# Kernel tuning notes

Measured on AMD Instinct MI355X. Metric: run time of the kernel, lower is better.

The kernel has to match this reference:

```python
import jax
import jax.numpy as jnp
from jax import lax

D_MODEL = 1024
BATCH = 16
SEQ = 256
DEPTH = 2
DEC_BATCH = 2
DEC_SEQ = 2048
PAST_LEN = 256

GRID_W = 64
HEAD_DIM = 64
NA_HEADS = 6
NA_WIN_ROWS = 8
NA_WIN_COLS = 16
ML_HEADS = 4
ML_CHUNK = 64
GQA_HEADS = 6
GQA_KV_HEADS = 2
Q_BLOCK = 128
ROPE_THETA = 10000.0
N_EXPERTS = 16
EC_CAPACITY = 2
EXPERT_HIDDEN = 2816
NORM_EPS = 1e-6
NA_W = NA_HEADS * HEAD_DIM
ML_W = ML_HEADS * HEAD_DIM
GQA_W = GQA_HEADS * HEAD_DIM
GQA_KV_W = GQA_KV_HEADS * HEAD_DIM
MIX_W = NA_W + ML_W + GQA_W
N_GATES = 4 * ML_HEADS
PROJ_SIZES = (NA_W, NA_W, NA_W, ML_W, ML_W, ML_W, ML_W, N_GATES, GQA_W, GQA_KV_W, GQA_KV_W)
PROJ_W = 3 * NA_W + 4 * ML_W + N_GATES + GQA_W + 2 * GQA_KV_W
DEEPNORM_ALPHA = (2 * DEPTH) ** 0.25
DEEPNORM_BETA = (8 * DEPTH) ** -0.25
ATTN_SCALE = HEAD_DIM ** -0.5
F32 = jnp.float32


def layer_norm(x, g, b):
    xf = x.astype(F32)
    mu = jnp.mean(xf, -1, keepdims=True)
    var = jnp.mean(jnp.square(xf - mu), -1, keepdims=True)
    return ((xf - mu) * lax.rsqrt(var + NORM_EPS) * g + b).astype(x.dtype)


def rms_norm(x, g):
    xf = x.astype(F32)
    return (xf * lax.rsqrt(jnp.mean(xf * xf, -1, keepdims=True) + NORM_EPS) * g).astype(x.dtype)


def adaln_modulation(cond, ada_w, ada_b):
    m = jax.nn.silu(cond) @ ada_w + ada_b
    return jnp.split(m, 6, axis=-1)


def modulate(x, shift, scale):
    return x * (1.0 + scale[:, None, :]) + shift[:, None, :]


def heads(a):
    return a.reshape(*a.shape[:-1], a.shape[-1] // HEAD_DIM, HEAD_DIM)


def split_projection(z):
    parts, start = [], 0
    for size in PROJ_SIZES:
        parts.append(z[..., start:start + size])
        start += size
    return parts


def axial_rope(n_tokens):
    t = jnp.arange(n_tokens)
    row = (t // GRID_W).astype(F32)
    col = (t % GRID_W).astype(F32)
    half = HEAD_DIM // 2
    inv = ROPE_THETA ** (-jnp.arange(0, half, 2, dtype=F32) / half)
    ang_r = row[:, None] * inv
    ang_c = col[:, None] * inv
    ang = jnp.concatenate([ang_r, ang_r, ang_c, ang_c], -1)
    return jnp.cos(ang), jnp.sin(ang)


def rotate_half(x):
    x1, x2 = jnp.split(x, 2, -1)
    return jnp.concatenate([-x2, x1], -1)


def apply_axial_rope(x, cos, sin):
    xf = x.astype(F32)
    xr, xc = jnp.split(xf, 2, -1)
    rot = jnp.concatenate([rotate_half(xr), rotate_half(xc)], -1)
    return (xf * cos[:, None, :] + rot * sin[:, None, :]).astype(x.dtype)


def dense_attention(q, k, v):
    B, S, Hq, d = q.shape
    Hk = k.shape[2]
    qg = q.reshape(B, S, Hk, Hq // Hk, d)
    s = jnp.einsum('bqhgd,bkhd->bhgqk', qg, k).astype(F32) * ATTN_SCALE
    p = jax.nn.softmax(s, -1).astype(v.dtype)
    o = jnp.einsum('bhgqk,bkhd->bqhgd', p, v)
    return o.reshape(B, S, Hq * d)


def neighbourhood_attention(q, k, v, rpb, ctx_k, ctx_v):
    B, L, H, d = q.shape
    rows = L // GRID_W
    kr = min(NA_WIN_ROWS, rows)
    kc = NA_WIN_COLS
    r = jnp.arange(rows)
    row_start = jnp.clip(r - kr // 2, 0, rows - kr)
    row_idx = row_start[:, None] + jnp.arange(kr)
    cq = jnp.arange(GRID_W)
    col_start = jnp.clip(cq - kc // 2, 0, GRID_W - kc)
    ck = jnp.arange(GRID_W)
    in_win = (ck[None, :] >= col_start[:, None]) & (ck[None, :] < col_start[:, None] + kc)
    dr = row_idx - r[:, None]
    dc = jnp.clip(ck[None, :] - cq[:, None], -(kc - 1), kc - 1)
    bias = rpb[:, dr[:, None, :, None] + NA_WIN_ROWS - 1, dc[None, :, None, :] + NA_WIN_COLS - 1]
    bias = jnp.transpose(bias, (1, 2, 0, 3, 4)).astype(F32)
    qg = q.reshape(B, rows, GRID_W, H, d)
    kg = k.reshape(B, rows, GRID_W, H, d)[:, row_idx]
    vg = v.reshape(B, rows, GRID_W, H, d)[:, row_idx]
    s_loc = jnp.einsum('brwhd,brjkhd->brwhjk', qg, kg).astype(F32) * ATTN_SCALE + bias[None]
    s_loc = jnp.where(in_win[None, None, :, None, None, :], s_loc, -jnp.inf)
    s_ctx = jnp.einsum('brwhd,bphd->brwhp', qg, ctx_k).astype(F32) * ATTN_SCALE
    n_loc = kr * GRID_W
    s = jnp.concatenate([s_loc.reshape(B, rows, GRID_W, H, n_loc), s_ctx], -1)
    p = jax.nn.softmax(s, -1).astype(v.dtype)
    p_loc = p[..., :n_loc].reshape(B, rows, GRID_W, H, kr, GRID_W)
    p_ctx = p[..., n_loc:]
    o = jnp.einsum('brwhjk,brjkhd->brwhd', p_loc, vg) + jnp.einsum('brwhp,bphd->brwhd', p_ctx, ctx_v)
    return o.reshape(B, L, H * d)


def gqa_latent(q, k, v, ctx_k, ctx_v):
    B, L, Hq, d = q.shape
    Hk = k.shape[2]
    keys = jnp.concatenate([ctx_k, k], 1)
    vals = jnp.concatenate([ctx_v, v], 1)
    qb = q.reshape(B, L // Q_BLOCK, Q_BLOCK, Hk, Hq // Hk, d).transpose(1, 0, 2, 3, 4, 5)

    def block(qi):
        s = jnp.einsum('bqhgd,bkhd->bhgqk', qi, keys).astype(F32) * ATTN_SCALE
        p = jax.nn.softmax(s, -1).astype(vals.dtype)
        return jnp.einsum('bhgqk,bkhd->bqhgd', p, vals)

    o = lax.map(block, qb)
    return o.transpose(1, 0, 2, 3, 4, 5).reshape(B, L, Hq * d)


def mlstm_chunked(q, k, v, log_i, log_f, c0, n0, m0):
    B, H, L, d = q.shape
    T = ML_CHUNK
    nc = L // T

    def to_chunks(a):
        return jnp.moveaxis(a.reshape(B, H, nc, T, *a.shape[3:]), 2, 0)

    xs = tuple(to_chunks(a) for a in (q, k, v, log_i, log_f))
    causal = jnp.tril(jnp.ones((T, T), bool))

    def step(carry, inp):
        c, n, m = carry
        qc, kc, vc, ic, fc = inp
        b = jnp.cumsum(fc, -1)
        dmat = b[..., :, None] - b[..., None, :] + ic[..., None, :]
        dmat = jnp.where(causal, dmat, -jnp.inf)
        m_inter = b + m[..., None]
        m_j = jnp.maximum(m_inter, jnp.max(dmat, -1))
        w = jnp.exp(dmat - m_j[..., None])
        decay = jnp.exp(m_inter - m_j)
        qk = jnp.einsum('bhjd,bhsd->bhjs', qc, kc) * w
        num = decay[..., None] * jnp.einsum('bhjk,bhkv->bhjv', qc, c) + jnp.einsum('bhjs,bhsv->bhjv', qk, vc)
        den = decay * jnp.einsum('bhjk,bhk->bhj', qc, n) + jnp.sum(qk, -1)
        h = num / jnp.maximum(jnp.abs(den), jnp.exp(-m_j))[..., None]
        b_last = b[..., -1]
        g = b_last[..., None] - b + ic
        m_new = jnp.maximum(b_last + m, jnp.max(g, -1))
        ws = jnp.exp(g - m_new[..., None])
        d_last = jnp.exp(b_last + m - m_new)
        c_new = d_last[..., None, None] * c + jnp.einsum('bhs,bhsk,bhsv->bhkv', ws, kc, vc)
        n_new = d_last[..., None] * n + jnp.einsum('bhs,bhsk->bhk', ws, kc)
        return (c_new, n_new, m_new), h

    (c, n, m), h = lax.scan(step, (c0, n0, m0), xs)
    h = jnp.moveaxis(h, 0, 2).reshape(B, H, L, d)
    return h, c, n, m


def mlstm_mix(ml, norm_g, c0, n0, m0):
    q, k, v, o, g = ml
    gi_f, gf_f, gi_b, gf_b = [jnp.swapaxes(a, 1, 2) for a in jnp.split(g.astype(F32), 4, -1)]
    c0, n0, m0 = c0.astype(F32), n0.astype(F32), m0.astype(F32)
    h_f, cf, nf, mf = mlstm_chunked(q, k, v, gi_f, jax.nn.log_sigmoid(gf_f), c0[:, 0], n0[:, 0], m0[:, 0])
    flip = lambda a: jnp.flip(a, 2)
    h_b, cb, nb, mb = mlstm_chunked(flip(q), flip(k), flip(v), flip(gi_b), jax.nn.log_sigmoid(flip(gf_b)),
                                    c0[:, 1], n0[:, 1], m0[:, 1])
    h = h_f + flip(h_b)
    mu = jnp.mean(h, -1, keepdims=True)
    var = jnp.mean(jnp.square(h - mu), -1, keepdims=True)
    h = (h - mu) * lax.rsqrt(var + NORM_EPS)
    B, H, L, d = h.shape
    h = jnp.swapaxes(h, 1, 2).reshape(B, L, H * d) * norm_g
    out = (h * jax.nn.sigmoid(o.astype(F32))).astype(o.dtype)
    return out, (jnp.stack([cf, cb], 1), jnp.stack([nf, nb], 1), jnp.stack([mf, mb], 1))


def mixer_inputs(h, w_in, b_gate, qk_norm_g):
    z = h @ w_in
    na_q, na_k, na_v, ml_q, ml_k, ml_v, ml_o, ml_g, gq_q, gq_k, gq_v = split_projection(z)
    to_bhld = lambda a: jnp.swapaxes(heads(a), 1, 2).astype(F32)
    na = (heads(na_q), heads(na_k), heads(na_v))
    ml = (to_bhld(ml_q), to_bhld(ml_k) * ATTN_SCALE, to_bhld(ml_v), ml_o, ml_g + b_gate)
    gq = (rms_norm(heads(gq_q), qk_norm_g[0]), rms_norm(heads(gq_k), qk_norm_g[1]), heads(gq_v))
    return na, ml, gq


def context_mixers(h, w_in, b_gate, qk_norm_g, ml_norm_g):
    na, ml, gq = mixer_inputs(h, w_in, b_gate, qk_norm_g)
    B = h.shape[0]
    zc = jnp.zeros((B, 2, ML_HEADS, HEAD_DIM, HEAD_DIM), F32)
    zn = jnp.zeros((B, 2, ML_HEADS, HEAD_DIM), F32)
    zm = jnp.zeros((B, 2, ML_HEADS), F32)
    out_a = dense_attention(*na)
    out_b, (sc, sn, sm) = mlstm_mix(ml, ml_norm_g, zc, zn, zm)
    out_c = dense_attention(*gq)
    mixed = jnp.concatenate([out_a, out_b, out_c], -1)
    return mixed, (na[1], na[2], gq[1], gq[2], sc, sn, sm)


def latent_mixers(h, w_in, b_gate, qk_norm_g, ml_norm_g, rpb, ck_a, cv_a, ck_c, cv_c, sc, sn, sm):
    na, ml, gq = mixer_inputs(h, w_in, b_gate, qk_norm_g)
    out_a = neighbourhood_attention(na[0], na[1], na[2], rpb, ck_a, cv_a)
    out_b, _ = mlstm_mix(ml, ml_norm_g, sc, sn, sm)
    cos, sin = axial_rope(h.shape[1])
    out_c = gqa_latent(apply_axial_rope(gq[0], cos, sin), apply_axial_rope(gq[1], cos, sin), gq[2], ck_c, cv_c)
    return jnp.concatenate([out_a, out_b, out_c], -1)


def expert_choice_ffn(x, router_w, w_gate, w_up, w_down):
    n = x.shape[0]
    cap = EC_CAPACITY * n // N_EXPERTS
    aff = jax.nn.softmax((x @ router_w).astype(F32), -1)
    g, idx = lax.top_k(aff.T, cap)
    xe = x[idx]
    hid = jax.nn.silu(jnp.einsum('ecd,edf->ecf', xe, w_gate)) * jnp.einsum('ecd,edf->ecf', xe, w_up)
# ... rest of the reference not shown
```

## Files before the change

kernel.hip:

```cpp
#ifndef EMU
#include <hip/hip_runtime.h>
#define DEV __device__ __forceinline__
#else
#define DEV static inline __attribute__((always_inline))
#endif
#include <stdint.h>
#include <stddef.h>

#ifndef CFG_D
#define CFG_D 1024
#define CFG_BATCH 16
#define CFG_SEQ 256
#define CFG_DEC_BATCH 2
#define CFG_DEC_SEQ 2048
#define CFG_PAST 256
#define CFG_EH 2816
#endif
constexpr int D = CFG_D, BATCH = CFG_BATCH, SEQ = CFG_SEQ, DEC_BATCH = CFG_DEC_BATCH, DEC_SEQ = CFG_DEC_SEQ, PAST = CFG_PAST, EH = CFG_EH;
constexpr int DEPTH = 2, HD = 64, NAH = 6, MLH = 4, GQH = 6, GQKV = 2, NEXP = 16, GRIDW = 64;
constexpr int NP = BATCH * SEQ, NS = DEC_BATCH * DEC_SEQ, NT = NP + NS, NCOND = 1 + DEC_BATCH;
constexpr int PROJ_W = 2832, MIXW = 1024;
constexpr int CAP_P = SEQ / 8, CAP_S = DEC_SEQ / 8, SLOTS = BATCH * CAP_P + DEC_BATCH * CAP_S;
constexpr int ROWS = DEC_SEQ / GRIDW, KR = ROWS < 8 ? ROWS : 8, KC = 16;
constexpr int NCH_P = SEQ / 64, NCH_S = DEC_SEQ / 64;
// ... 79 lines not shown
#else
    return __builtin_bit_cast(bf16_t, (__bf16)f);
#endif
}
DEV unsigned pack2(float a, float b) {
#ifdef EMU
    return (unsigned)f2bf(a) | ((unsigned)f2bf(b) << 16);
#else
    typedef __bf16 b2 __attribute__((ext_vector_type(2))); b2 r; r[0] = (__bf16)a; r[1] = (__bf16)b; return __builtin_bit_cast(unsigned, r);
#endif
}
DEV float fexp(float x) {
#ifdef EMU
    return expf(x);
#else
    return __expf(x);
#endif
}
DEV float fexp2(float x) {
#ifdef EMU
    return exp2f(x);
#else
    return __builtin_amdgcn_exp2f(x);
#endif
}
DEV float frcp(float x) {
#ifdef EMU
    return 1.f / x;
#else
    return __builtin_amdgcn_rcpf(x);
#endif
}
DEV float sigmoidf_(float x) { return frcp(1.f + fexp(-x)); }
DEV float siluf_(float x) { return x * frcp(1.f + fexp(-x)); }
DEV float flog(float x) {
#ifdef EMU
    return logf(x);
#else
    return __logf(x);
#endif
}
DEV float frsqrt(float x) {
#ifdef EMU
    return 1.f / sqrtf(x);
#else
    return __builtin_amdgcn_rsqf(x);
#endif
}
DEV float logsigmoidf_(float x) { return fminf(x, 0.f) - flog(1.f + fexp(-fabsf(x))); }
DEV f16v mfma32(s8v a, s8v b, f16v c) {
#ifdef EMU
    return emu_mfma_32x32x16_bf16(a, b, c);
#else
    typedef __bf16 bf8 __attribute__((ext_vector_type(8)));
    return __builtin_amdgcn_mfma_f32_32x32x16_bf16(__builtin_bit_cast(bf8, a), __builtin_bit_cast(bf8, b), c, 0, 0, 0);
#endif
}
DEV s4v lds_tr16(const void* p) {
#ifdef EMU
    return emu_ds_read_tr16_b64(p);
#else
    typedef s4v __attribute__((address_space(3))) * lp;
    return __builtin_amdgcn_ds_read_tr16_b64_v4i16((lp)(p));
#endif
}
#ifdef EMU
DEV float wave_sum(float v) { for (int m = 32; m >= 1; m >>= 1) v += __shfl_xor(v, m); return v; }
#else
template <int CTRL, int RM> DEV float dpp_f(float v) { return __builtin_bit_cast(float, __builtin_amdgcn_update_dpp(0, __builtin_bit_cast(int, v), CTRL, RM, 0xF, false)); }
DEV float wave_sum(float v) {
    v += dpp_f<0xB1, 0xF>(v); v += dpp_f<0x4E, 0xF>(v); v += dpp_f<0x141, 0xF>(v); v += dpp_f<0x140, 0xF>(v);
    v += dpp_f<0x142, 0xA>(v); v += dpp_f<0x143, 0xC>(v);
    return __builtin_bit_cast(float, __builtin_amdgcn_readlane(__builtin_bit_cast(int, v), 63));
}
#endif
DEV float wave_max(float v) { for (int m = 32; m >= 1; m >>= 1) v = fmaxf(v, __shfl_xor(v, m)); return v; }
DEV f16v f16zero() { f16v z; for (int i = 0; i < 16; ++i) z[i] = 0.f; return z; }

#ifdef EMU
#define VGPR_PIN(x) do {} while (0)
#define SGPR_PIN(x) do {} while (0)
#define SCHED_FENCE() do {} while (0)
#define CFENCE() do {} while (0)
#else
#define SCHED_FENCE() __builtin_amdgcn_sched_barrier(0)
#define SGPR_PIN(x) asm volatile("" : "+s"(x))
#define VGPR_PIN(x) asm volatile("" : "+v"(x))
#define CFENCE() asm volatile("" ::: "memory")
#endif
#ifdef EMU
DEV int get_tid() { return (int)threadIdx.x; }
#else
DEV int get_tid() { int t = threadIdx.x; asm volatile("" : "+v"(t)); return t; }
#endif
struct UnitIter { int i, end, step; };
DEV UnitIter unit_iter(int NU) {
    const int G = (int)gridDim.x, b = (int)blockIdx.x;
    UnitIter it;
#ifndef XCD_MODE
#define XCD_MODE 0
#endif
    if ((G & 7) == 0 && (NU & 7) == 0) { const int W = G >> 3, x = XCD_MODE ? b / W : b & 7, j = XCD_MODE ? b % W : b >> 3, C = NU >> 3; it.i = x * C + j; it.end = (x + 1) * C; it.step = W; }
    else { it.i = b; it.end = NU; it.step = G; }
    return it;
}
DEV int tok_cond(int t) { return t < NP ? 0 : 1 + (t - NP) / DEC_SEQ; }

#ifndef EMU
#define XB_TMO      128
#define XB_XCNT(j)  (256  + 64 * (j))
#define XB_XSUB(j)  (1280 + 64 * (j))
#define XB_XGEN(j)  (2304 + 64 * (j))
#define XB_TOP      3328
#define XB_TOPGEN   3392
#define XCD_BAR_WORDS 3456
#define XB_SPIN_CAP (1u << 20)
#define LAS __attribute__((address_space(3)))
__device__ __forceinline__ unsigned xb_ld(unsigned* p)              { return __hip_atomic_load(p, __ATOMIC_RELAXED, __HIP_MEMORY_SCOPE_AGENT); }
__device__ __forceinline__ unsigned xb_add(unsigned* p, unsigned v) { return __hip_atomic_fetch_add(p, v, __ATOMIC_RELAXED, __HIP_MEMORY_SCOPE_AGENT); }
__device__ __forceinline__ unsigned xb_xcc_id() { return (unsigned)__builtin_amdgcn_s_getreg((3 << 11) | 20) & 0xFu; }
#define XB_SPIN(cond, bar) do { unsigned _sp = 0; while (cond) { __builtin_amdgcn_s_sleep(1); \
    if ((++_sp & 255u) == 0u) { if (xb_ld(&(bar)[XB_TMO])) break; if (_sp > XB_SPIN_CAP) { atomicAdd(&(bar)[XB_TMO], 1u); break; } } } } while (0)
struct XcdBarrier { unsigned* bar; unsigned x; volatile LAS unsigned* st; };
__device__ __forceinline__ XcdBarrier xcd_barrier_post(unsigned* bar, volatile LAS unsigned* st) {
    XcdBarrier b; b.bar = bar; b.x = xb_xcc_id(); b.st = st;
    if (threadIdx.x == 0) (void)xb_add(&bar[XB_XCNT(b.x)], 1u);
    return b;
}
__device__ __forceinline__ void xcd_barrier_complete(unsigned* bar, unsigned x, unsigned& nloc, unsigned& nx) {
    const unsigned G = gridDim.x * gridDim.y * gridDim.z;
    unsigned sum, cnt, mine, sp = 0u;
    for (;;) {
        sum = 0u; cnt = 0u; mine = 0u;
#pragma unroll
        for (unsigned j = 0; j < 16; ++j) { const unsigned c = xb_ld(&bar[XB_XCNT(j)]); sum += c; cnt += (c > 0u) ? 1u : 0u; mine = (j == x) ? c : mine; }
        if (sum == G) break;
        __builtin_amdgcn_s_sleep(1);
        if ((++sp & 255u) == 0u) { if (xb_ld(&bar[XB_TMO])) break; if (sp > XB_SPIN_CAP) { atomicAdd(&bar[XB_TMO], 1u); break; } }
    }
    nloc = mine > 0u ? mine : 1u; nx = cnt > 0u ? cnt : 1u;
}
__device__ __forceinline__ void xcd_barrier(const XcdBarrier& b) {
    asm volatile("s_waitcnt vmcnt(0)" ::: "memory");
    __syncthreads();
    if (threadIdx.x == 0) {
        unsigned* bar = b.bar;
        __builtin_amdgcn_s_waitcnt(0);
        unsigned nloc = b.st[0], nx = b.st[1];
        if (nloc == 0u) { xcd_barrier_complete(bar, b.x, nloc, nx); b.st[0] = nloc; b.st[1] = nx; }
        const unsigned old = xb_add(&bar[XB_XSUB(b.x)], 1u);
        const unsigned gen = old / nloc;
        if (old + 1u == (gen + 1u) * nloc) {
            __builtin_amdgcn_fence(__ATOMIC_RELEASE, "agent");
            asm volatile("s_waitcnt vmcnt(0)" ::: "memory");
            const unsigned og = xb_add(&bar[XB_TOP], 1u);
            const unsigned tg = og / nx;
            if (og + 1u == (tg + 1u) * nx) xb_add(&bar[XB_TOPGEN], 1u);
            else XB_SPIN(xb_ld(&bar[XB_TOPGEN]) == tg, bar);
            __builtin_amdgcn_fence(__ATOMIC_ACQUIRE, "agent");
            xb_add(&bar[XB_XGEN(b.x)], 1u);
            asm volatile("s_waitcnt vmcnt(0)" ::: "memory");
        } else {
            XB_SPIN(xb_ld(&bar[XB_XGEN(b.x)]) == gen, bar);
            __builtin_amdgcn_fence(__ATOMIC_ACQUIRE, "agent");
            asm volatile("s_waitcnt vmcnt(0)" ::: "memory");
        }
    }
    __syncthreads();
}
#endif
constexpr int QUEUE_WORD0 = 4096;

constexpr int LROW = 144;
constexpr int GEMM_AS = 256 * LROW;
constexpr int GEMM_BS = 64 * (256 * 2 + 64);
constexpr int SMEM_XB = 2 * GEMM_AS + 2 * GEMM_BS;
constexpr int SMEM_AUX = SMEM_XB + 64;
constexpr int SMEM_BYTES = SMEM_AUX + 2048;

#ifdef EMU
struct BufRsrc { const char* base; };
DEV BufRsrc make_rsrc(const void* p) { BufRsrc r; r.base = (const char*)p; return r; }
DEV float buf_load_f32(BufRsrc r, unsigned voff, unsigned soff) { return *(const float*)(r.base + voff + soff); }
DEV u4v buf_load_b128(BufRsrc r, unsigned voff, unsigned soff) { return *(const u4v*)(r.base + voff + soff); }
#else
typedef __amdgpu_buffer_rsrc_t BufRsrc;
DEV BufRsrc make_rsrc(const void* p) { return __builtin_amdgcn_make_buffer_rsrc((void*)p, 0, 0x7fffffff, 0x00020000); }
DEV float buf_load_f32(BufRsrc r, unsigned voff, unsigned soff) { return __builtin_bit_cast(float, __builtin_amdgcn_raw_buffer_load_b32(r, voff, soff, 0)); }
DEV u4v buf_load_b128(BufRsrc r, unsigned voff, unsigned soff) { return __builtin_amdgcn_raw_buffer_load_b128(r, voff, soff, 0); }
#endif
#ifdef EMU
#define WAVE_SYNC() do { (void)__shfl(0, 0); } while (0)
#else
#define WAVE_SYNC() asm volatile("s_waitcnt lgkmcnt(0)" ::: "memory")
#endif
DEV char* wave_stage_ptr(char* smem, int wave) { return smem + (wave < 4 ? GEMM_AS + wave * 9216 : 2 * GEMM_AS + GEMM_BS + (wave - 4) * 9216); }
DEV void stage64_write_bf16(char* stg, int tt, const f16v& v0, const f16v& v1, int l31, int h) {
    char* row = stg + (tt * 32 + l31) * LROW;
#pragma unroll
    for (int ft = 0; ft < 2; ++ft) {
        const f16v& v = ft ? v1 : v0;
#pragma unroll
        for (int g = 0; g < 4; ++g) { u2v pk; pk[0] = pack2(v[4 * g], v[4 * g + 1]); pk[1] = pack2(v[4 * g + 2], v[4 * g + 3]); *(u2v*)(row + (ft * 32 + 8 * g + 4 * h) * 2) = pk; }
    }
}
DEV void stage64_write4(char* stg, int row, int col, float a, float b, float c, float d) {
    u2v pk; pk[0] = pack2(a, b); pk[1] = pack2(c, d); *(u2v*)(stg + row * LROW + col * 2) = pk;
}
DEV void stage64_flush_bf16(const char* stg, bf16_t* dst0, size_t row_stride, int lane) {
    WAVE_SYNC();
#pragma unroll
    for (int i = 0; i < 8; ++i) { const int r = (lane >> 3) + 8 * i, c = lane & 7; const u4v v = *(const u4v*)(stg + r * LROW + c * 16); *(u4v*)(dst0 + (size_t)r * row_stride + c * 8) = v; }
    WAVE_SYNC();
}
template <int NTW, int VAR, class Epi>
DEV void gemm_tile(char* smem, BufRsrc ars, unsigned ao0, unsigned ao1, unsigned ao2, unsigned ao3,
                   BufRsrc brs, unsigned bvo, unsigned blds, unsigned ldb4, int K, Epi&& epi) {
    constexpr int BN = 64 * NTW, NLD = 2 * NTW, KSTEP = 64 / NLD, RSB = BN * 2 + 64;
    const int tid = get_tid(), lane = tid & 63, wave = tid >> 6, wm = wave & 3, wn = wave >> 2, h = lane >> 5, l31 = lane & 31;
    char* As = smem; char* Bs = smem + 2 * GEMM_AS;
    constexpr int BSZ = GEMM_BS;
    const int ar = tid >> 3, ac = tid & 7;
    u4v areg[2]; f4v b0[NLD], b1[NLD];
    if (VAR & 3) { for (int i = 0; i < 2; ++i) areg[i] = (u4v){1u, 2u, 3u, 4u}; for (int j = 0; j < NLD; ++j) { b0[j] = (f4v){1.f, 1.f, 1.f, 1.f}; b1[j] = (f4v){2.f, 2.f, 2.f, 2.f}; } }
    f16v acc[NTW][2];
#pragma unroll
    for (int i = 0; i < NTW; ++i) { acc[i][0] = f16zero(); acc[i][1] = f16zero(); }
    auto gloadA = [&](int k0, bool real, int half) {
        if (VAR & 2) return;
        const unsigned so = real ? k0 * 2 : 0u;
        areg[0] = buf_load_b128(ars, real ? (half ? ao2 : ao0) : 0u, so); areg[1] = buf_load_b128(ars, real ? (half ? ao3 : ao1) : 0u, so);
    };
    auto gloadB = [&](int k0, bool real, f4v (&br)[NLD]) {
        if (VAR & 1) return;
        const unsigned vo = real ? bvo : 0u; const int kk = real ? k0 : 0;
        unsigned so = (unsigned)kk * ldb4;
#pragma unroll
        for (int j = 0; j < NLD; ++j) { br[j] = __builtin_bit_cast(f4v, buf_load_b128(brs, vo, so)); so += KSTEP * ldb4; SGPR_PIN(so); }
    };
    auto gloadB1 = [&](int k0, bool real, f4v (&br)[NLD], int j) {
        if (VAR & 1) return;
        br[j] = __builtin_bit_cast(f4v, buf_load_b128(brs, real ? bvo : 0u, (unsigned)((real ? k0 : 0) + j * KSTEP) * ldb4));
    };
    auto lstoreA = [&](int buf, int half) {
        if (VAR & 16) return;
        char* ab = As + buf * GEMM_AS + (ar + half * 128) * LROW + ac * 16;
        *(u4v*)(ab) = areg[0]; *(u4v*)(ab + 64 * LROW) = areg[1];
    };
    auto lstoreB1 = [&](int buf, const f4v (&br)[NLD], int j) {
        if (VAR & 16) return;
        u2v v; v[0] = pack2(br[j][0], br[j][1]); v[1] = pack2(br[j][2], br[j][3]); *(u2v*)(Bs + buf * BSZ + blds + j * KSTEP * RSB) = v;
    };
    auto lstoreB = [&](int buf, const f4v (&br)[NLD]) {
        if (VAR & 16) return;
        char* bb = Bs + buf * BSZ + blds;
#pragma unroll
        for (int j = 0; j < NLD; ++j) { u2v v; v[0] = pack2(br[j][0], br[j][1]); v[1] = pack2(br[j][2], br[j][3]); *(u2v*)(bb + j * KSTEP * RSB) = v; }
    };
    const unsigned btr = (unsigned)(8 * h + ((lane & 15) >> 2)) * RSB + (unsigned)((((lane >> 4) & 1) * 16 + 4 * (lane & 3)) * 2) + (unsigned)(wn * NTW * 32) * 2;
    const unsigned atr = (unsigned)(wm * 64 + l31) * LROW + h * 16;
    auto rdw = [&](int buf, int s, int ft) -> s8v {
        if (VAR & 64) { s8v z; for (int q = 0; q < 8; ++q) z[q] = (short)(0x3f80 + ft); return z; }
        const char* bb = Bs + buf * BSZ + btr + s * 16 * RSB + ft * 64;
        const s4v lo = lds_tr16(bb), hi = lds_tr16(bb + 4 * RSB);
        s8v wf; wf[0] = lo[0]; wf[1] = lo[1]; wf[2] = lo[2]; wf[3] = lo[3]; wf[4] = hi[0]; wf[5] = hi[1]; wf[6] = hi[2]; wf[7] = hi[3];
        return wf;
    };
    auto compute2 = [&](int buf, int s0, auto&& hook) {
        if (VAR & 8) { for (int g = 0; g < 2 * NTW; ++g) hook(g); return; }
        const char* ab = As + buf * GEMM_AS + atr;
        s8v xa[2];
        if (VAR & 64) { for (int q = 0; q < 8; ++q) { xa[0][q] = 0x3f80; xa[1][q] = 0x3f80; } } else { xa[0] = *(const s8v*)(ab + s0 * 32); xa[1] = *(const s8v*)(ab + 32 * LROW + s0 * 32); }
        s8v wcur = rdw(buf, s0, 0);
#pragma unroll
        for (int g = 0; g < 2 * NTW; ++g) {
            const int ft = g % NTW;
            s8v wnext = wcur;
            if (g + 1 < 2 * NTW) wnext = rdw(buf, s0 + (g + 1) / NTW, (g + 1) % NTW);
            if (VAR & 4) { acc[ft][0][0] += __builtin_bit_cast(float, (int)wcur[0] | ((int)xa[0][1] << 16)); acc[ft][1][0] += __builtin_bit_cast(float, (int)wcur[1] | ((int)xa[1][1] << 16)); }
            else { acc[ft][0] = mfma32(wcur, xa[0], acc[ft][0]); acc[ft][1] = mfma32(wcur, xa[1], acc[ft][1]); }
            if (g == NTW - 1 && !(VAR & 64)) { xa[0] = *(const s8v*)(ab + (s0 + 1) * 32); xa[1] = *(const s8v*)(ab + 32 * LROW + (s0 + 1) * 32); }
            wcur = wnext;
            hook(g);
            SCHED_FENCE();
        }
    };
    auto nohook = [](int) {};
    const int nk = K / 64;
    if (NTW == 2) {
        u4v a0[4], a1[4];
        if (VAR & 3) { for (int i = 0; i < 4; ++i) { a0[i] = (u4v){1u, 2u, 3u, 4u}; a1[i] = (u4v){1u, 2u, 3u, 4u}; } }
        auto gA = [&](int k0, bool real, u4v (&ar4)[4]) {
            if (VAR & 2) return;
            const unsigned so = real ? k0 * 2 : 0u;
            ar4[0] = buf_load_b128(ars, real ? ao0 : 0u, so); ar4[1] = buf_load_b128(ars, real ? ao1 : 0u, so);
            ar4[2] = buf_load_b128(ars, real ? ao2 : 0u, so); ar4[3] = buf_load_b128(ars, real ? ao3 : 0u, so);
        };
        auto sA = [&](int buf, const u4v (&ar4)[4]) {
            if (VAR & 16) return;
            char* ab = As + buf * GEMM_AS + ar * LROW + ac * 16;
#pragma unroll
            for (int i = 0; i < 4; ++i) *(u4v*)(ab + i * 64 * LROW) = ar4[i];
        };
        gA(0, true, a0); gloadB(0, true, b0); gA(64, true, a1); gloadB(64, true, b1);
        sA(0, a0); lstoreB(0, b0);
        __syncthreads();
        for (int kt = 0; kt < nk; kt += 2) {
            const bool t2 = kt + 2 < nk;
            gA((kt + 2) * 64, t2, a0);
            compute2(0, 0, [&](int g) { gloadB1((kt + 2) * 64, t2, b0, g); });
            compute2(0, 2, [&](int g) { lstoreB1(1, b1, g); });
            sA(1, a1);
            __syncthreads();
            gA((kt + 3) * 64, t2, a1);
            compute2(1, 0, [&](int g) { gloadB1((kt + 3) * 64, t2, b1, g); });
            compute2(1, 2, [&](int g) { lstoreB1(0, b0, g); });
            sA(0, a0);
            __syncthreads();
        }
    } else {
    {
        u4v at0, at1;
        gloadA(0, true, 0);
        if (!(VAR & 2)) { at0 = buf_load_b128(ars, ao2, 0); at1 = buf_load_b128(ars, ao3, 0); } else { at0 = areg[0]; at1 = areg[1]; }
        gloadB(0, true, b0); gloadB(64, true, b1);
        lstoreA(0, 0);
        if (!(VAR & 16)) { char* ab = As + (ar + 128) * LROW + ac * 16; *(u4v*)(ab) = at0; *(u4v*)(ab + 64 * LROW) = at1; }
        lstoreB(0, b0);
    }
    __syncthreads();
    for (int kt = 0; kt < nk; kt += 2) {
        const bool t2 = kt + 2 < nk;
        gloadA((kt + 1) * 64, true, 0);
        compute2(0, 0, [&](int g) { lstoreB1(1, b1, g); });
        lstoreA(1, 0);
        gloadA((kt + 1) * 64, true, 1);
        compute2(0, 2, [&](int g) { gloadB1((kt + 2) * 64, t2, b0, g); });
        lstoreA(1, 1);
        __syncthreads();
        gloadA((kt + 2) * 64, t2, 0);
        compute2(1, 0, [&](int g) { lstoreB1(0, b0, g); });
        lstoreA(0, 0);
        gloadA((kt + 2) * 64, t2, 1);
        compute2(1, 2, [&](int g) { gloadB1((kt + 3) * 64, t2, b1, g); });
        lstoreA(0, 1);
        __syncthreads();
    }
    }
    if (VAR & 32) { float t = 0.f; for (int i = 0; i < NTW; ++i) t += acc[i][0][0] + acc[i][1][5]; if (t == 123.456f) *(float*)smem = t; }
    else epi(acc);
}

DEV void phase_ada(const Params& p, char* smem) {
    const int tid = get_tid();
    float* siluS = (float*)smem;
    float* red = (float*)(smem + NCOND * D * 4);
    for (int i = tid; i < NCOND * D; i += 512) {
        const int cnd = i / D, k = i % D;
        const float c = cnd == 0 ? p.in[I_CCTX][k] : p.in[I_C][(cnd - 1) * D + k];
        siluS[i] = c * frcp(1.f + fexp(-c));
    }
    __syncthreads();
    constexpr int CPL = 6 * D / 32, NCHUNK = DEPTH * CPL, KG = D / 16;
    float* mods = (float*)(p.ws + WS_MODS);
    const int col = tid & 31, kg = tid >> 5;
    for (int u = blockIdx.x; u < NCHUNK; u += gridDim.x) {
        const int l = u / CPL, c0 = (u % CPL) * 32;
        const float* W = p.in[I_ADAW] + (size_t)l * D * 6 * D + c0 + col;
        float acc[NCOND];
#pragma unroll
        for (int c = 0; c < NCOND; ++c) acc[c] = 0.f;
#pragma unroll 8
        for (int k = kg * KG; k < kg * KG + KG; ++k) {
            const float w = W[(size_t)k * 6 * D];
#pragma unroll
            for (int c = 0; c < NCOND; ++c) acc[c] += siluS[c * D + k] * w;
        }
#pragma unroll
        for (int c = 0; c < NCOND; ++c) red[(kg * NCOND + c) * 32 + col] = acc[c];
        __syncthreads();
        if (tid < 32 * NCOND) {
            const int c = tid >> 5, cc = tid & 31;
            float s = 0.f;
            for (int g = 0; g < 16; ++g) s += red[(g * NCOND + c) * 32 + cc];
            mods[((size_t)l * NCOND + c) * 6 * D + c0 + cc] = s + p.in[I_ADAB][(size_t)l * 6 * D + c0 + cc];
        }
        __syncthreads();
    }
    const int gtid = blockIdx.x * 512 + tid, gsz = gridDim.x * 512;
    float* rope = (float*)(p.ws + WS_ROPE);
    for (int i = gtid; i < 64 * 16; i += gsz) {
        const int pos = i >> 4, fi = i & 15;
        const float inv = fexp2(-(float)(2 * fi) * (13.287712379549449f / 32.f));
        const float ang = (float)pos * inv;
#ifdef EMU
        rope[2 * i] = cosf(ang); rope[2 * i + 1] = sinf(ang);
#else
        rope[2 * i] = __cosf(ang); rope[2 * i + 1] = __sinf(ang);
#endif
    }
    constexpr int NNA = DEC_BATCH * DEPTH * PAST * NAH * HD, NGQ = DEC_BATCH * DEPTH * PAST * GQKV * HD;
    bf16_t* cnak = (bf16_t*)(p.ws + WS_CNAK); bf16_t* cnav = (bf16_t*)(p.ws + WS_CNAV);
    bf16_t* cgqk = (bf16_t*)(p.ws + WS_CGQK); bf16_t* cgqv = (bf16_t*)(p.ws + WS_CGQV);
    for (int i = gtid; i < NNA; i += gsz) { cnak[i] = f2bf(p.in[I_CNAK][i]); cnav[i] = f2bf(p.in[I_CNAV][i]); }
    for (int i = gtid; i < NGQ; i += gsz) { cgqk[i] = f2bf(p.in[I_CGQK][i]); cgqv[i] = f2bf(p.in[I_CGQV][i]); }
}

constexpr int EPL = D / 64;
constexpr int W16ROW = 20;
template <int MODE>
DEV void phase_rows(const Params& p, char* smem, int l) {
    const int tid = get_tid(), lane = tid & 63, wave = tid >> 6;
    float* W16 = (float*)smem;
    const bool need_w = (MODE == 1) || (l < DEPTH);
    if (need_w) {
        for (int i = tid; i < D * 4; i += 512) {
            const int k = i >> 2, q = i & 3;
            const float* src = (MODE == 1) ? p.in[I_RW] + ((size_t)l * D + k) * 16 + q * 4 : p.in[I_WIN] + ((size_t)l * D + k) * PROJ_W + 2176 + q * 4;
            *(f4v*)(W16 + k * W16ROW + q * 4) = *(const f4v*)src;
        }
    }
    __syncthreads();
    const float* mods = (const float*)(p.ws + WS_MODS);
    for (int t = blockIdx.x * 8 + wave; t < NT; t += gridDim.x * 8) {
        const int cnd = tok_cond(t);
        float v[EPL];
        if (MODE == 0 && l == 0) {
            const float* xr = t < NP ? p.in[I_XP] + (size_t)t * D : p.in[I_XS] + (size_t)(t - NP) * D;
#pragma unroll
            for (int j = 0; j < EPL; ++j) v[j] = xr[lane + 64 * j];
        } else if (MODE == 0) {
            const float* x1 = (const float*)(p.ws + WS_X1) + (size_t)t * D;
            const float* g2 = mods + ((size_t)(l - 1) * NCOND + cnd) * 6 * D + 5 * D;
            float f[EPL], xv[EPL], gv[EPL];
#pragma unroll
            for (int j = 0; j < EPL; ++j) { f[j] = 0.f; xv[j] = x1[lane + 64 * j]; gv[j] = g2[lane + 64 * j]; }
            const int* ts = (const int*)(p.ws + WS_TOKSLOT) + (size_t)t * 16;
            const int myslot = lane < 16 ? ts[lane] : -1;
            unsigned vm = (unsigned)__ballot(myslot >= 0);
            while (vm) {
                const int e = __builtin_ctz(vm); vm &= vm - 1u;
                const int slot = __shfl(myslot, e);
                const bf16_t* yr = (const bf16_t*)(p.ws + WS_YE) + ((size_t)e * SLOTS + slot) * D;
#pragma unroll
                for (int j = 0; j < EPL; ++j) f[j] += bf2f(yr[lane + 64 * j]);
            }
#pragma unroll
            for (int j = 0; j < EPL; ++j) v[j] = ALPHA * xv[j] + gv[j] * f[j];
        } else {
            const float* u = (const float*)(p.ws + WS_U) + (size_t)t * D;
#pragma unroll
            for (int j = 0; j < EPL; ++j) v[j] = u[lane + 64 * j];
        }
        if (!(MODE == 0 && l == 0)) {
            const int li = (MODE == 0) ? (l - 1) * 2 + 1 : l * 2;
            const float* lg = p.in[I_LNG] + (size_t)li * D; const float* lb = p.in[I_LNB] + (size_t)li * D;
            float g[EPL], bb[EPL];
#pragma unroll
            for (int j = 0; j < EPL; ++j) { g[j] = lg[lane + 64 * j]; bb[j] = lb[lane + 64 * j]; }
            float s = 0.f;
#pragma unroll
            for (int j = 0; j < EPL; ++j) s += v[j];
            const float mu = wave_sum(s) * (1.f / D);
            float q = 0.f;
#pragma unroll
            for (int j = 0; j < EPL; ++j) { const float dlt = v[j] - mu; q += dlt * dlt; }
            const float rstd = frsqrt(wave_sum(q) * (1.f / D) + EPS);
            float* dst = (MODE == 1) ? (float*)(p.ws + WS_X1) + (size_t)t * D
                       : (l == DEPTH) ? (t < NP ? p.out + O_YP + (size_t)t * D : p.out + O_YS + (size_t)(t - NP) * D) : (float*)(p.ws + WS_XBUF) + (size_t)t * D;
#pragma unroll
            for (int j = 0; j < EPL; ++j) { v[j] = (v[j] - mu) * rstd * g[j] + bb[j]; dst[lane + 64 * j] = v[j]; }
        }
        if (MODE == 1 || l < DEPTH) {
            const float* sh = mods + ((size_t)l * NCOND + cnd) * 6 * D + (MODE == 1 ? 3 * D : 0); const float* sc = sh + D;
            bf16_t* hb = (bf16_t*)(p.ws + (MODE == 1 ? WS_H2 : WS_HMOD)) + (size_t)t * D;
            {
                float s1[EPL], s0[EPL];
#pragma unroll
                for (int j = 0; j < EPL; ++j) { s1[j] = sc[lane + 64 * j]; s0[j] = sh[lane + 64 * j]; }
#pragma unroll
                for (int j = 0; j < EPL; ++j) { v[j] = v[j] * (1.f + s1[j]) + s0[j]; hb[lane + 64 * j] = f2bf(v[j]); }
            }
            CFENCE();
            float a16[16];
#pragma unroll
            for (int e = 0; e < 16; ++e) a16[e] = 0.f;
#pragma unroll
            for (int j = 0; j < EPL; ++j) {
                const float hv = v[j];
                const float* wr = W16 + (lane + 64 * j) * W16ROW;
#pragma unroll
                for (int q = 0; q < 4; ++q) { const f4v w4 = *(const f4v*)(wr + 4 * q); a16[4 * q] += hv * w4[0]; a16[4 * q + 1] += hv * w4[1]; a16[4 * q + 2] += hv * w4[2]; a16[4 * q + 3] += hv * w4[3]; }
                if (j & 1) CFENCE();
            }
            float mine = -1e30f;
#pragma unroll
            for (int e = 0; e < 16; ++e) { const float sm = wave_sum(a16[e]); if (lane == e) mine = sm; }
            if (MODE == 0) {
                if (lane < 16) ((float*)(p.ws + WS_GATES))[(size_t)t * 16 + lane] = mine + p.in[I_BGATE][l * 16 + lane];
            } else {
                float mx = mine;
                for (int m = 8; m >= 1; m >>= 1) mx = fmaxf(mx, __shfl_xor(mx, m));
                const float ex = lane < 16 ? fexp(mine - mx) : 0.f;
                float sm = ex;
                for (int m = 8; m >= 1; m >>= 1) sm += __shfl_xor(sm, m);
                if (lane < 16) ((float*)(p.ws + WS_AFF))[(size_t)t * 16 + lane] = ex / sm;
            }
        }
    }
}

template <int NPL>
DEV void topk_wave(const Params& p, int tb, int cap, int sbase, int e, int lane) {
    const float* aff = (const float*)(p.ws + WS_AFF);
    int* idx = (int*)(p.ws + WS_IDX); float* gsel = (float*)(p.ws + WS_GSEL); int* tokslot = (int*)(p.ws + WS_TOKSLOT);
    unsigned bits[NPL];
#pragma unroll
    for (int i = 0; i < NPL; ++i) bits[i] = __builtin_bit_cast(unsigned, aff[(size_t)(tb + lane + 64 * i) * 16 + e]);
    unsigned T = 0u;
    for (int b = 30; b >= 0; --b) {
        const unsigned cand = T | (1u << b);
        int cnt = 0;
#pragma unroll
        for (int i = 0; i < NPL; ++i) cnt += __popcll(__ballot(bits[i] >= cand));
        if (cnt >= cap) T = cand;
    }
    int ngt = 0;
#pragma unroll
    for (int i = 0; i < NPL; ++i) ngt += __popcll(__ballot(bits[i] > T));
    int need_eq = cap - ngt, run = 0;
    const unsigned long long lt = (1ull << lane) - 1ull;
#pragma unroll
    for (int i = 0; i < NPL; ++i) {
        const bool eq = bits[i] == T;
        const unsigned long long meq = __ballot(eq);
        const int eqrank = __popcll(meq & lt);
        const bool sel = bits[i] > T || (eq && eqrank < need_eq);
        const unsigned long long ms = __ballot(sel);
        const int t = tb + lane + 64 * i;
        if (sel) { const int slot = sbase + run + __popcll(ms & lt); idx[e * SLOTS + slot] = t; gsel[e * SLOTS + slot] = __builtin_bit_cast(float, bits[i]); tokslot[(size_t)t * 16 + e] = slot; }
        else tokslot[(size_t)t * 16 + e] = -1;
        run += __popcll(ms);
        const int neq = __popcll(meq); need_eq -= neq < need_eq ? neq : need_eq;
    }
}
DEV void phase_topk(const Params& p, char* smem) {
    (void)smem;
    const int tid = get_tid(), lane = tid & 63;
    constexpr int US = DEC_BATCH * NEXP, UP = BATCH * NEXP;
    const int gw = blockIdx.x + gridDim.x * (tid >> 6), nw = gridDim.x * 8;
    for (int u = gw; u < US + UP; u += nw) {
        if (u < US) { const int b = u / NEXP, e = u % NEXP; topk_wave<DEC_SEQ / 64>(p, NP + b * DEC_SEQ, CAP_S, BATCH * CAP_P + b * CAP_S, e, lane); }
        else { const int uu = u - US; const int b = uu / NEXP, e = uu % NEXP; topk_wave<SEQ / 64>(p, b * SEQ, CAP_P, b * CAP_P, e, lane); }
    }
}

DEV void store_head_f32(float* dst_f32, const f16v& v0, const f16v& v1, int h) {
#pragma unroll
    for (int ft = 0; ft < 2; ++ft) {
        const f16v& v = ft ? v1 : v0;
#pragma unroll
        for (int g = 0; g < 4; ++g) { f4v o; o[0] = v[4 * g]; o[1] = v[4 * g + 1]; o[2] = v[4 * g + 2]; o[3] = v[4 * g + 3]; *(f4v*)(dst_f32 + ft * 32 + 8 * g + 4 * h) = o; }
    }
}
template <int VAR>
DEV void phase_inproj(const Params& p, char* smem, int l) {
    constexpr int NJ = 22, NU = (NT / 256) * NJ;
    const int tid = get_tid(), lane = tid & 63, wave = tid >> 6, wm = wave & 3, wn = wave >> 2, h = lane >> 5, l31 = lane & 31;
    const bf16_t* hmod = (const bf16_t*)(p.ws + WS_HMOD);
    const float* rope = (const float*)(p.ws + WS_ROPE);
    constexpr int NMB = NT / 256, RPX = (NMB % 8 == 0) ? NMB / 8 : NMB;
    const UnitIter it = unit_iter(NU);
    for (int u = it.i; u < it.end; u += it.step) {
        const int mb = (u / (RPX * NJ)) * RPX + u % RPX, j = (u / RPX) % NJ;
        const int colbase = j < 17 ? 128 * j : 2192 + 128 * (j - 17);
        const unsigned ao = ((unsigned)(mb * 256 + (tid >> 3)) * D + (tid & 7) * 8) * 2;
        const unsigned bvo = (unsigned)(colbase + 4 * (tid & 31)) * 4 + (unsigned)(tid >> 5) * (PROJ_W * 4);
        const unsigned blds = (unsigned)(tid >> 5) * 320u + (unsigned)(tid & 31) * 8u;
        gemm_tile<2, VAR>(smem, make_rsrc(hmod), ao, ao + 128u * D, ao + 256u * D, ao + 384u * D, make_rsrc(p.in[I_WIN] + (size_t)l * D * PROJ_W), bvo, blds, PROJ_W * 4, D, [&](f16v (&acc)[2][2]) {
            int lane_e = lane; VGPR_PIN(lane_e); const int lane = lane_e, l31 = lane_e & 31, h = lane_e >> 5; (void)l31; (void)h;
            const int cb = colbase + wn * 64;
            char* stg = wave_stage_ptr(smem, wave);
            const int t0 = mb * 256 + wm * 64;
            const bool isP = t0 < NP;
            bf16_t* dstb; size_t dstride;
            int f32out = 0, fhead = 0, fheads = 0; size_t fbase = 0;
            int mode = 0;
            if (cb < 1152) {
                const int seg = cb / 384, head = (cb % 384) / 64;
                dstb = (bf16_t*)(p.ws + (seg == 0 ? WS_NAQ : seg == 1 ? WS_NAK : WS_NAV)) + (size_t)t0 * 384 + head * 64; dstride = 384;
                if (seg >= 1 && isP) { f32out = 1; fbase = seg == 1 ? O_NAK : O_NAV; fhead = head; fheads = NAH; }
            } else if (cb < 2176) {
                const int seg = (cb - 1152) / 256, head = ((cb - 1152) % 256) / 64;
                dstb = (bf16_t*)(p.ws + (seg == 0 ? WS_MLQ : seg == 1 ? WS_MLK : seg == 2 ? WS_MLV : WS_MLO)) + (size_t)t0 * 256 + head * 64; dstride = 256;
                mode = seg == 1 ? 1 : 0;
            } else {
                const int c2 = cb - 2192;
                if (c2 < 384) { dstb = (bf16_t*)(p.ws + WS_GQQ) + (size_t)t0 * 384 + (c2 / 64) * 64; dstride = 384; mode = 2; }
                else if (c2 < 512) { const int head = (c2 - 384) / 64; dstb = (bf16_t*)(p.ws + WS_GQK) + (size_t)t0 * 128 + head * 64; dstride = 128; mode = 3;
                                     if (isP) { f32out = 1; fbase = O_GQK; fhead = head; fheads = GQKV; } }
                else { const int head = (c2 - 512) / 64; dstb = (bf16_t*)(p.ws + WS_GQV) + (size_t)t0 * 128 + head * 64; dstride = 128;
                       if (isP) { f32out = 1; fbase = O_GQV; fhead = head; fheads = GQKV; } }
            }
#pragma unroll
            for (int tt = 0; tt < 2; ++tt) {
                const int t = t0 + tt * 32 + l31;
                f16v v0 = acc[0][tt], v1 = acc[1][tt];
                if (mode == 1) { v0 *= ATT_SCALE; v1 *= ATT_SCALE; }
                if (mode >= 2) {
                    float ss = 0.f;
#pragma unroll
                    for (int r = 0; r < 16; ++r) ss += v0[r] * v0[r] + v1[r] * v1[r];
                    ss += __shfl_xor(ss, 32);
                    const float rn = frsqrt(ss * (1.f / 64.f) + EPS);
                    const float* gq = p.in[I_QKG] + ((size_t)l * 2 + (mode == 2 ? 0 : 1)) * 64;
#pragma unroll
                    for (int r = 0; r < 16; ++r) {
                        const int d = (r & 3) + 8 * (r >> 2) + 4 * h;
                        v0[r] *= rn * gq[d]; v1[r] *= rn * gq[32 + d];
                    }
                }
                if (f32out) { const int bP = t / SEQ, sP = t % SEQ; store_head_f32(p.out + fbase + ((((size_t)bP * DEPTH + l) * SEQ + sP) * fheads + fhead) * 64, v0, v1, h); }
                if (mode >= 2 && !isP) {
                    const int pos = (t - NP) % DEC_SEQ, prow = pos / GRIDW, pcol = pos % GRIDW;
#pragma unroll
                    for (int rr = 0; rr < 8; ++rr) {
                        const int fi = (rr & 3) + 8 * ((rr >> 2) & 1) + 4 * h;
                        const float c0 = rope[(prow * 16 + fi) * 2], s0 = rope[(prow * 16 + fi) * 2 + 1];
                        const float c1 = rope[(pcol * 16 + fi) * 2], s1 = rope[(pcol * 16 + fi) * 2 + 1];
                        const float a_lo = v0[rr], a_hi = v0[rr + 8]; v0[rr] = a_lo * c0 - a_hi * s0; v0[rr + 8] = a_hi * c0 + a_lo * s0;
                        const float b_lo = v1[rr], b_hi = v1[rr + 8]; v1[rr] = b_lo * c1 - b_hi * s1; v1[rr + 8] = b_hi * c1 + b_lo * s1;
                    }
                }
                stage64_write_bf16(stg, tt, v0, v1, l31, h);
            }
            stage64_flush_bf16(stg, dstb, dstride, lane);
        });
    }
}

template <int VAR>
DEV void phase_outproj(const Params& p, char* smem, int l) {
    constexpr int NC = D / 128, NU = (NT / 256) * NC;
    const int tid = get_tid(), lane = tid & 63, wave = tid >> 6, wm = wave & 3, wn = wave >> 2, h = lane >> 5, l31 = lane & 31;
    const bf16_t* mixed = (const bf16_t*)(p.ws + WS_MIXED);
    const float* mods = (const float*)(p.ws + WS_MODS);
    float* U = (float*)(p.ws + WS_U);
    constexpr int NMB = NT / 256, RPX = (NMB % 8 == 0) ? NMB / 8 : NMB;
    const UnitIter it = unit_iter(NU);
    for (int u = it.i; u < it.end; u += it.step) {
        const int mb = (u / (RPX * NC)) * RPX + u % RPX, cbk = (u / RPX) % NC;
        const unsigned ao = ((unsigned)(mb * 256 + (tid >> 3)) * MIXW + (tid & 7) * 8) * 2;
        const unsigned bvo = (unsigned)(cbk * 128 + 4 * (tid & 31)) * 4 + (unsigned)(tid >> 5) * (D * 4);
        const unsigned blds = (unsigned)(tid >> 5) * 320u + (unsigned)(tid & 31) * 8u;
        gemm_tile<2, VAR>(smem, make_rsrc(mixed), ao, ao + 128u * MIXW, ao + 256u * MIXW, ao + 384u * MIXW, make_rsrc(p.in[I_WOUT] + (size_t)l * MIXW * D), bvo, blds, D * 4, MIXW, [&](f16v (&acc)[2][2]) {
            int lane_e = lane; VGPR_PIN(lane_e); const int lane = lane_e, l31 = lane_e & 31, h = lane_e >> 5; (void)l31; (void)h;
            char* stg = wave_stage_ptr(smem, wave);
            const int t0 = mb * 256 + wm * 64;
            const float* g1 = mods + ((size_t)l * NCOND + tok_cond(t0)) * 6 * D + 2 * D;
#pragma unroll
            for (int ft = 0; ft < 2; ++ft) {
#pragma unroll
                for (int tt = 0; tt < 2; ++tt)
#pragma unroll
                    for (int g = 0; g < 4; ++g) { f4v o; o[0] = acc[ft][tt][4 * g]; o[1] = acc[ft][tt][4 * g + 1]; o[2] = acc[ft][tt][4 * g + 2]; o[3] = acc[ft][tt][4 * g + 3];
                        *(f4v*)(stg + (tt * 32 + l31) * LROW + (8 * g + 4 * h) * 4) = o; }
                WAVE_SYNC();
                const int f0 = cbk * 128 + wn * 64 + ft * 32 + (lane & 7) * 4;
                const f4v gv = *(const f4v*)(g1 + f0);
#pragma unroll
                for (int i = 0; i < 8; ++i) {
                    const int r = (lane >> 3) + 8 * i, t = t0 + r;
                    const f4v a = *(const f4v*)(stg + r * LROW + (lane & 7) * 16);
                    const float* xr = (l == 0) ? (t < NP ? p.in[I_XP] + (size_t)t * D : p.in[I_XS] + (size_t)(t - NP) * D) : (const float*)(p.ws + WS_XBUF) + (size_t)t * D;
                    const f4v xv = *(const f4v*)(xr + f0);
                    f4v o;
#pragma unroll
                    for (int q = 0; q < 4; ++q) o[q] = ALPHA * xv[q] + gv[q] * a[q];
                    *(f4v*)(U + (size_t)t * D + f0) = o;
                }
                WAVE_SYNC();
            }
        });
    }
}

template <int VAR>
DEV void phase_gateup(const Params& p, char* smem, int l) {
    constexpr int NRB = SLOTS / 256, NCB = EH / 128, NU = NEXP * NCB * NRB;
    const int tid = get_tid(), lane = tid & 63, wave = tid >> 6, wm = wave & 3, wn = wave >> 2, h = lane >> 5, l31 = lane & 31;
    const bf16_t* h2 = (const bf16_t*)(p.ws + WS_H2);
    const int* idx = (const int*)(p.ws + WS_IDX);
    bf16_t* hid = (bf16_t*)(p.ws + WS_HID);
    constexpr int TPC = NU / 8;
#ifdef GU_FORCE_HALF
    constexpr int HT = GU_FORCE_HALF;
#else
    constexpr int HT = (NU % 8 == 0 && TPC % 32 == 16) ? 16 : 0;
#endif
    constexpr int UPC = TPC + HT;
    const bool chunked = (gridDim.x & 7) == 0 && (NU & 7) == 0;
    const UnitIter it = unit_iter(chunked ? 8 * UPC : NU);
    for (int uu = it.i; uu < it.end; uu += it.step) {
        int u = uu, half = -1;
        if (chunked) { const int x = uu / UPC, v = uu % UPC; if (v < TPC - HT) u = x * TPC + v; else { const int hv = v - (TPC - HT); u = x * TPC + (TPC - HT) + (hv >> 1); half = hv & 1; } }
        const int rb = u % NRB, cbk = (u / NRB) % NCB, e = u / (NRB * NCB);
        const int* ip = idx + e * SLOTS + rb * 256 + (tid >> 3);
        const unsigned a0 = ((unsigned)ip[0] * D + (tid & 7) * 8) * 2, a1 = ((unsigned)ip[64] * D + (tid & 7) * 8) * 2;
        const unsigned a2 = ((unsigned)ip[128] * D + (tid & 7) * 8) * 2, a3 = ((unsigned)ip[192] * D + (tid & 7) * 8) * 2;
#ifdef EMU
        const int bw = tid >> 6;
#else
        const int bw = __builtin_amdgcn_readfirstlane(tid >> 6);
#endif
        const int is_up = bw & 1;
        const float* wmat = (is_up ? p.in[I_WU] : p.in[I_WG]) + ((size_t)l * NEXP + e) * D * EH;
        if (half < 0) {
        const int bkr = 2 * (bw >> 1) + ((tid >> 5) & 1), hc = 4 * (tid & 31);
        const int ncol = (hc >> 6) * 128 + (2 * ((hc >> 5) & 1) + is_up) * 32 + (hc & 31);
        const unsigned bvo = (unsigned)(cbk * 128 + hc) * 4 + (unsigned)bkr * (EH * 4);
        const unsigned blds = (unsigned)bkr * 576u + (unsigned)ncol * 2u;
        gemm_tile<4, VAR>(smem, make_rsrc(h2), a0, a1, a2, a3, make_rsrc(wmat), bvo, blds, EH * 4, D, [&](f16v (&acc)[4][2]) {
            int lane_e = lane; VGPR_PIN(lane_e); const int lane = lane_e, l31 = lane_e & 31, h = lane_e >> 5; (void)l31; (void)h;
            char* stg = wave_stage_ptr(smem, wave);
#pragma unroll
            for (int tt = 0; tt < 2; ++tt)
#pragma unroll
                for (int pr = 0; pr < 2; ++pr)
#pragma unroll
                    for (int g = 0; g < 4; ++g) {
                        float o[4];
#pragma unroll
                        for (int q = 0; q < 4; ++q) o[q] = siluf_(acc[2 * pr][tt][4 * g + q]) * acc[2 * pr + 1][tt][4 * g + q];
                        stage64_write4(stg, tt * 32 + l31, pr * 32 + 8 * g + 4 * h, o[0], o[1], o[2], o[3]);
                    }
            stage64_flush_bf16(stg, hid + ((size_t)e * SLOTS + rb * 256 + wm * 64) * EH + cbk * 128 + wn * 64, EH, lane);
        });
        } else {
        const int bkr = 4 * (bw >> 1) + ((tid >> 4) & 3), hc = 4 * (tid & 15);
        const int ncol = (hc >> 5) * 64 + is_up * 32 + (hc & 31);
        const unsigned bvo = (unsigned)(cbk * 128 + half * 64 + hc) * 4 + (unsigned)bkr * (EH * 4);
        const unsigned blds = (unsigned)bkr * 320u + (unsigned)ncol * 2u;
        gemm_tile<2, VAR>(smem, make_rsrc(h2), a0, a1, a2, a3, make_rsrc(wmat), bvo, blds, EH * 4, D, [&](f16v (&acc)[2][2]) {
            int lane_e = lane; VGPR_PIN(lane_e); const int lane = lane_e, l31 = lane_e & 31, h = lane_e >> 5; (void)l31; (void)h;
            char* stg = wave_stage_ptr(smem, wave);
#pragma unroll
            for (int tt = 0; tt < 2; ++tt)
#pragma unroll
                for (int g = 0; g < 4; ++g) {
                    float o[4];
#pragma unroll
                    for (int q = 0; q < 4; ++q) o[q] = siluf_(acc[0][tt][4 * g + q]) * acc[1][tt][4 * g + q];
                    stage64_write4(stg, tt * 32 + l31, 8 * g + 4 * h, o[0], o[1], o[2], o[3]);
                }
            WAVE_SYNC();
            bf16_t* dst0 = hid + ((size_t)e * SLOTS + rb * 256 + wm * 64) * EH + cbk * 128 + half * 64 + wn * 32;
// ... 648 lines not shown
```

Before: 1.374 ms.

## Interleave GEMM A/B global loads with MFMA groups and prefetch next row in rows phase

In the two-tile GEMM path, the A-tile global loads and LDS stores are split per 64-row chunk and issued inside the MFMA compute groups instead of as bulk blocks between them. In the single-tile path, B global loads and LDS stores now alternate across compute groups rather than being clustered. The row-wise LayerNorm phase software-prefetches the next token's row and slot indices while processing the current one. The aim is to hide global memory latency behind compute, at the cost of more live registers and possible lower occupancy.

```diff
diff --git a/kernel.hip b/kernel.hip
--- a/kernel.hip
+++ b/kernel.hip
@@ -405,20 +405,25 @@
 #pragma unroll
             for (int i = 0; i < 4; ++i) *(u4v*)(ab + i * 64 * LROW) = ar4[i];
         };
+        auto gA1 = [&](int k0, bool real, u4v (&ar4)[4], int i) {
+            if (VAR & 2) return;
+            const unsigned ao = i == 0 ? ao0 : i == 1 ? ao1 : i == 2 ? ao2 : ao3;
+            ar4[i] = buf_load_b128(ars, real ? ao : 0u, real ? k0 * 2 : 0u);
+        };
+        auto sA1 = [&](int buf, const u4v (&ar4)[4], int i) {
+            if (VAR & 16) return;
+            *(u4v*)(As + buf * GEMM_AS + (ar + i * 64) * LROW + ac * 16) = ar4[i];
+        };
         gA(0, true, a0); gloadB(0, true, b0); gA(64, true, a1); gloadB(64, true, b1);
         sA(0, a0); lstoreB(0, b0);
         __syncthreads();
         for (int kt = 0; kt < nk; kt += 2) {
             const bool t2 = kt + 2 < nk;
-            gA((kt + 2) * 64, t2, a0);
-            compute2(0, 0, [&](int g) { gloadB1((kt + 2) * 64, t2, b0, g); });
-            compute2(0, 2, [&](int g) { lstoreB1(1, b1, g); });
-            sA(1, a1);
+            compute2(0, 0, [&](int g) { gA1((kt + 2) * 64, t2, a0, g); gloadB1((kt + 2) * 64, t2, b0, g); });
+            compute2(0, 2, [&](int g) { sA1(1, a1, g); lstoreB1(1, b1, g); });
             __syncthreads();
-            gA((kt + 3) * 64, t2, a1);
-            compute2(1, 0, [&](int g) { gloadB1((kt + 3) * 64, t2, b1, g); });
-            compute2(1, 2, [&](int g) { lstoreB1(0, b0, g); });
-            sA(0, a0);
+            compute2(1, 0, [&](int g) { gA1((kt + 3) * 64, t2, a1, g); gloadB1((kt + 3) * 64, t2, b1, g); });
+            compute2(1, 2, [&](int g) { sA1(0, a0, g); lstoreB1(0, b0, g); });
             __syncthreads();
         }
     } else {
@@ -435,17 +440,17 @@
     for (int kt = 0; kt < nk; kt += 2) {
         const bool t2 = kt + 2 < nk;
         gloadA((kt + 1) * 64, true, 0);
-        compute2(0, 0, [&](int g) { lstoreB1(1, b1, g); });
+        compute2(0, 0, [&](int g) { if (g & 1) gloadB1((kt + 2) * 64, t2, b0, g >> 1); else lstoreB1(1, b1, g >> 1); });
         lstoreA(1, 0);
         gloadA((kt + 1) * 64, true, 1);
-        compute2(0, 2, [&](int g) { gloadB1((kt + 2) * 64, t2, b0, g); });
+        compute2(0, 2, [&](int g) { if (g & 1) gloadB1((kt + 2) * 64, t2, b0, 4 + (g >> 1)); else lstoreB1(1, b1, 4 + (g >> 1)); });
         lstoreA(1, 1);
         __syncthreads();
         gloadA((kt + 2) * 64, t2, 0);
-        compute2(1, 0, [&](int g) { lstoreB1(0, b0, g); });
+        compute2(1, 0, [&](int g) { if (g & 1) gloadB1((kt + 3) * 64, t2, b1, g >> 1); else lstoreB1(0, b0, g >> 1); });
         lstoreA(0, 0);
         gloadA((kt + 2) * 64, t2, 1);
-        compute2(1, 2, [&](int g) { gloadB1((kt + 3) * 64, t2, b1, g); });
+        compute2(1, 2, [&](int g) { if (g & 1) gloadB1((kt + 3) * 64, t2, b1, 4 + (g >> 1)); else lstoreB1(0, b0, 4 + (g >> 1)); });
         lstoreA(0, 1);
         __syncthreads();
     }
@@ -525,21 +530,32 @@
     }
     __syncthreads();
     const float* mods = (const float*)(p.ws + WS_MODS);
-    for (int t = blockIdx.x * 8 + wave; t < NT; t += gridDim.x * 8) {
+    auto load_row = [&](int t, float (&vr)[EPL], int& ms) {
+        const float* rp = (MODE == 1) ? (const float*)(p.ws + WS_U) + (size_t)t * D
+                        : (l == 0) ? (t < NP ? p.in[I_XP] + (size_t)t * D : p.in[I_XS] + (size_t)(t - NP) * D) : (const float*)(p.ws + WS_X1) + (size_t)t * D;
+#pragma unroll
+        for (int j = 0; j < EPL; ++j) vr[j] = rp[lane + 64 * j];
+        if (MODE == 0 && l > 0) ms = lane < 16 ? ((const int*)(p.ws + WS_TOKSLOT))[(size_t)t * 16 + lane] : -1;
+    };
+    const int tstride = gridDim.x * 8;
+    float vr[EPL]; int ms = -1;
+    {
+        const int t0 = blockIdx.x * 8 + wave;
+        if (t0 < NT) load_row(t0, vr, ms);
+    }
+    for (int t = blockIdx.x * 8 + wave; t < NT; t += tstride) {
         const int cnd = tok_cond(t);
+        float vn[EPL]; int msn = -1;
+#pragma unroll
+        for (int j = 0; j < EPL; ++j) vn[j] = 0.f;
+        if (t + tstride < NT) load_row(t + tstride, vn, msn);
         float v[EPL];
-        if (MODE == 0 && l == 0) {
-            const float* xr = t < NP ? p.in[I_XP] + (size_t)t * D : p.in[I_XS] + (size_t)(t - NP) * D;
-#pragma unroll
-            for (int j = 0; j < EPL; ++j) v[j] = xr[lane + 64 * j];
-        } else if (MODE == 0) {
-            const float* x1 = (const float*)(p.ws + WS_X1) + (size_t)t * D;
+        if (MODE == 0 && l > 0) {
             const float* g2 = mods + ((size_t)(l - 1) * NCOND + cnd) * 6 * D + 5 * D;
-            float f[EPL], xv[EPL], gv[EPL];
-#pragma unroll
-            for (int j = 0; j < EPL; ++j) { f[j] = 0.f; xv[j] = x1[lane + 64 * j]; gv[j] = g2[lane + 64 * j]; }
-            const int* ts = (const int*)(p.ws + WS_TOKSLOT) + (size_t)t * 16;
-            const int myslot = lane < 16 ? ts[lane] : -1;
+            float f[EPL], gv[EPL];
+#pragma unroll
+            for (int j = 0; j < EPL; ++j) { f[j] = 0.f; gv[j] = g2[lane + 64 * j]; }
+            const int myslot = ms;
             unsigned vm = (unsigned)__ballot(myslot >= 0);
             while (vm) {
                 const int e = __builtin_ctz(vm); vm &= vm - 1u;
@@ -549,12 +565,14 @@
                 for (int j = 0; j < EPL; ++j) f[j] += bf2f(yr[lane + 64 * j]);
             }
 #pragma unroll
-            for (int j = 0; j < EPL; ++j) v[j] = ALPHA * xv[j] + gv[j] * f[j];
+            for (int j = 0; j < EPL; ++j) v[j] = ALPHA * vr[j] + gv[j] * f[j];
         } else {
-            const float* u = (const float*)(p.ws + WS_U) + (size_t)t * D;
-#pragma unroll
-            for (int j = 0; j < EPL; ++j) v[j] = u[lane + 64 * j];
-        }
+#pragma unroll
+            for (int j = 0; j < EPL; ++j) v[j] = vr[j];
+        }
+#pragma unroll
+        for (int j = 0; j < EPL; ++j) vr[j] = vn[j];
+        ms = msn;
         if (!(MODE == 0 && l == 0)) {
             const int li = (MODE == 0) ? (l - 1) * 2 + 1 : l * 2;
             const float* lg = p.in[I_LNG] + (size_t)li * D; const float* lb = p.in[I_LNB] + (size_t)li * D;
```

Result: no change. 1.360 ms (-1.0%).
